# Kernel optimization log

Hardware: AMD Instinct MI355X
Metric: run time of the kernel (lower is better)

Reference implementation:

```python
"""Hybrid parallel-head-group backbone block for a diffusion / flow-matching generator.

Inputs:
  x      (BATCH, SEQ, D_MODEL)      noisy latent tokens (flattened GRID_W-wide latent grid)
  c      (BATCH, D_MODEL)           per-sample conditioning vector (timestep + pooled condition)
  ctx    (BATCH, CTX_LEN, D_MODEL)  context tokens (un-noised prefix, no grid / no position)
  c_ctx  (D_MODEL,)                 learned constant conditioning vector for context tokens
  per-layer parameters stacked on a leading DEPTH axis.
Output:
  latent stream (BATCH, SEQ, D_MODEL) after DEPTH layers.

Each layer: adaLN-modulated pre-RMSNorm -> one combined input projection whose columns are
partitioned into four head groups (MLA attention, GQA attention with 2-D axial rotary,
chunked gMLP spatial gating, 2-D Fourier mixing), each branch multiplied by its own SiLU
gate path, concatenated and sent through one output projection, added to the residual with
the adaLN gate. Context tokens run through the same weights (modulated by c_ctx) and read
only context; latent tokens read latent + context keys in one softmax.
"""
import jax, jax.numpy as jnp
from jax import lax

D_MODEL = 1024
BATCH = 16
SEQ = 2048
DEPTH = 2

GRID_W = 64
CTX_LEN = 256
BRANCH_W = D_MODEL // 4
D_MIX = 4 * BRANCH_W

MLA_V_DIM = 64
MLA_HEADS = BRANCH_W // MLA_V_DIM
MLA_NOPE_DIM = 64
MLA_ROPE_DIM = 32
MLA_QK_DIM = MLA_NOPE_DIM + MLA_ROPE_DIM
MLA_Q_RANK = 192
MLA_KV_RANK = 128

GQA_HEAD_DIM = 64
GQA_HEADS = BRANCH_W // GQA_HEAD_DIM
GQA_KV_HEADS = GQA_HEADS // 2

CHUNK = 128
CM_GROUPS = 4
CM_GDIM = BRANCH_W // CM_GROUPS

FNET_GROUPS = 4

Q_BLOCK = 128
ROPE_THETA = 10000.0
EPS = 1e-6

IN_SPLITS = (
    MLA_Q_RANK, MLA_KV_RANK, MLA_ROPE_DIM, BRANCH_W,
    GQA_HEADS * GQA_HEAD_DIM, GQA_KV_HEADS * GQA_HEAD_DIM, GQA_KV_HEADS * GQA_HEAD_DIM, BRANCH_W,
    BRANCH_W, BRANCH_W, BRANCH_W,
    BRANCH_W, BRANCH_W,
)
IN_WIDTH = sum(IN_SPLITS)
SPLIT_IDX = tuple(sum(IN_SPLITS[: i + 1]) for i in range(len(IN_SPLITS) - 1))


def rmsnorm(x, g):
    xf = x.astype(jnp.float32)
    y = xf * lax.rsqrt(jnp.mean(xf * xf, axis=-1, keepdims=True) + EPS)
    return (y * g.astype(jnp.float32)).astype(x.dtype)


def layernorm(x, g, b):
    xf = x.astype(jnp.float32)
    mu = jnp.mean(xf, axis=-1, keepdims=True)
    var = jnp.mean(jnp.square(xf - mu), axis=-1, keepdims=True)
    y = (xf - mu) * lax.rsqrt(var + EPS)
    return (y * g.astype(jnp.float32) + b.astype(jnp.float32)).astype(x.dtype)


def rope_1d(x, pos):
    d = x.shape[-1]
    inv = ROPE_THETA ** (-jnp.arange(0, d, 2, dtype=jnp.float32) / d)
    ang = pos.astype(jnp.float32)[:, None] * inv[None, :]
    cos = jnp.concatenate([jnp.cos(ang), jnp.cos(ang)], -1)[:, None, :]
    sin = jnp.concatenate([jnp.sin(ang), jnp.sin(ang)], -1)[:, None, :]
    xf = x.astype(jnp.float32)
    rot = jnp.concatenate([-xf[..., d // 2:], xf[..., : d // 2]], -1)
    return (xf * cos + rot * sin).astype(x.dtype)


def axial_rope(x, row, col):
    half = x.shape[-1] // 2
    return jnp.concatenate([rope_1d(x[..., :half], row), rope_1d(x[..., half:], col)], -1)


def attend(q, k, v):
    B, S, H, dk = q.shape
    Hk, dv = k.shape[2], v.shape[-1]
    G = H // Hk
    scale = dk ** -0.5
    nb = S // Q_BLOCK
    qb = q.reshape(B, nb, Q_BLOCK, Hk, G, dk).transpose(1, 0, 2, 3, 4, 5)

    def block(qblk):
        s = jnp.einsum("bqkgd,blkd->bkgql", qblk, k).astype(jnp.float32) * scale
        pr = jax.nn.softmax(s, axis=-1).astype(v.dtype)
        return jnp.einsum("bkgql,blkd->bqkgd", pr, v)

    out = lax.map(block, qb)
    return out.transpose(1, 0, 2, 3, 4, 5).reshape(B, S, H * dv)


def attn_features(parts, p, row, col):
    cq, ckv, kr = parts[0], parts[1], parts[2]
    q2, k2, v2 = parts[4], parts[5], parts[6]
    B, S, _ = cq.shape
    q1 = (rmsnorm(cq, p["mla_q_norm"]) @ p["mla_w_uq"]).reshape(B, S, MLA_HEADS, MLA_QK_DIM)
    kv = (rmsnorm(ckv, p["mla_kv_norm"]) @ p["mla_w_ukv"]).reshape(B, S, MLA_HEADS, MLA_NOPE_DIM + MLA_V_DIM)
    k_nope, v1 = kv[..., :MLA_NOPE_DIM], kv[..., MLA_NOPE_DIM:]
    k_rope = jnp.broadcast_to(kr[:, :, None, :], (B, S, MLA_HEADS, MLA_ROPE_DIM))
    k1 = jnp.concatenate([k_nope, k_rope], -1)
    q1 = rmsnorm(q1, p["mla_qn"])
    k1 = rmsnorm(k1, p["mla_kn"])
    q2 = rmsnorm(q2.reshape(B, S, GQA_HEADS, GQA_HEAD_DIM), p["gqa_qn"])
    k2 = rmsnorm(k2.reshape(B, S, GQA_KV_HEADS, GQA_HEAD_DIM), p["gqa_kn"])
    v2 = v2.reshape(B, S, GQA_KV_HEADS, GQA_HEAD_DIM)
    if row is not None:
        q1 = jnp.concatenate([q1[..., :MLA_NOPE_DIM], axial_rope(q1[..., MLA_NOPE_DIM:], row, col)], -1)
        k1 = jnp.concatenate([k1[..., :MLA_NOPE_DIM], axial_rope(k1[..., MLA_NOPE_DIM:], row, col)], -1)
        q2 = axial_rope(q2, row, col)
        k2 = axial_rope(k2, row, col)
    return q1, k1, v1, q2, k2, v2


def chunk_mlp(u, v, p):
    B, S, W = v.shape
    vn = layernorm(v, p["cm_ln_g"], p["cm_ln_b"]).reshape(B, S // CHUNK, CHUNK, CM_GROUPS, CM_GDIM)
    s = jnp.einsum("gpq,bnqgc->bnpgc", p["cm_w_s"], vn) + p["cm_b_s"].T[:, :, None]
    return u * s.reshape(B, S, W)


def fourier(f, w_f):
    B, S, W = f.shape
    ff = f.astype(jnp.float32).reshape(B, S, FNET_GROUPS, W // FNET_GROUPS)
    y = jnp.fft.fft2(ff, axes=(1, 3), norm="ortho").real.astype(f.dtype).reshape(B, S, W)
    return y @ w_f


def merge(parts, att_a, att_b, p):
    ga, gb, u, vc, gc, f, gd = parts[3], parts[7], parts[8], parts[9], parts[10], parts[11], parts[12]
    ya = att_a * jax.nn.silu(ga)
    yb = att_b * jax.nn.silu(gb)
    yc = chunk_mlp(u, vc, p) * jax.nn.silu(gc)
    yd = fourier(f, p["fnet_w"]) * jax.nn.silu(gd)
    return jnp.concatenate([ya, yb, yc, yd], -1) @ p["w_out"]


def layer(x, ctx, c, c_ctx, p, row, col, update_ctx):
    sh, sc, gt = jnp.split(jax.nn.silu(c) @ p["w_mod"] + p["b_mod"], 3, axis=-1)
    shc, scc, gtc = jnp.split(jax.nn.silu(c_ctx) @ p["w_mod"] + p["b_mod"], 3, axis=-1)
    hx = rmsnorm(x, p["norm_g"]) * (1.0 + sc[:, None, :]) + sh[:, None, :]
    hc = rmsnorm(ctx, p["norm_g"]) * (1.0 + scc) + shc
    px = jnp.split(hx @ p["w_in"], SPLIT_IDX, axis=-1)
    pc = jnp.split(hc @ p["w_in"], SPLIT_IDX, axis=-1)
    qa_x, ka_x, va_x, qb_x, kb_x, vb_x = attn_features(px, p, row, col)
    qa_c, ka_c, va_c, qb_c, kb_c, vb_c = attn_features(pc, p, None, None)
    att_a = attend(qa_x, jnp.concatenate([ka_x, ka_c], 1), jnp.concatenate([va_x, va_c], 1))
    att_b = attend(qb_x, jnp.concatenate([kb_x, kb_c], 1), jnp.concatenate([vb_x, vb_c], 1))
    x_new = x + gt[:, None, :] * merge(px, att_a, att_b, p)
    if update_ctx:
        att_ac = attend(qa_c, ka_c, va_c)
        att_bc = attend(qb_c, kb_c, vb_c)
        ctx = ctx + gtc * merge(pc, att_ac, att_bc, p)
    return x_new, ctx


def setup_inputs(seed: int = 0) -> dict:
    key = jax.random.key(seed)
    ks = jax.random.split(key, 24)
    f32 = jnp.float32

    def nrm(k, shape, scale):
        return jax.random.normal(k, shape, f32) * scale

    def gain(k, shape):
        return 1.0 + 0.02 * jax.random.normal(k, shape, f32)

    L, D = DEPTH, D_MODEL
    return {
        "x": nrm(ks[0], (BATCH, SEQ, D), 1.0),
        "c": nrm(ks[1], (BATCH, D), 1.0),
        "ctx": nrm(ks[2], (BATCH, CTX_LEN, D), 1.0),
        "c_ctx": nrm(ks[3], (D,), 1.0),
        "norm_g": gain(ks[4], (L, D)),
        "w_mod": nrm(ks[5], (L, D, 3 * D), 0.5 * D ** -0.5),
        "b_mod": nrm(ks[6], (L, 3 * D), 0.02),
        "w_in": nrm(ks[7], (L, D, IN_WIDTH), D ** -0.5),
        "mla_q_norm": gain(ks[8], (L, MLA_Q_RANK)),
        "mla_w_uq": nrm(ks[9], (L, MLA_Q_RANK, MLA_HEADS * MLA_QK_DIM), MLA_Q_RANK ** -0.5),
        "mla_kv_norm": gain(ks[10], (L, MLA_KV_RANK)),
        "mla_w_ukv": nrm(ks[11], (L, MLA_KV_RANK, MLA_HEADS * (MLA_NOPE_DIM + MLA_V_DIM)), MLA_KV_RANK ** -0.5),
        "mla_qn": gain(ks[12], (L, MLA_QK_DIM)),
        "mla_kn": gain(ks[13], (L, MLA_QK_DIM)),
        "gqa_qn": gain(ks[14], (L, GQA_HEAD_DIM)),
        "gqa_kn": gain(ks[15], (L, GQA_HEAD_DIM)),
        "cm_ln_g": gain(ks[16], (L, BRANCH_W)),
        "cm_ln_b": nrm(ks[17], (L, BRANCH_W), 0.02),
        "cm_w_s": nrm(ks[18], (L, CM_GROUPS, CHUNK, CHUNK), CHUNK ** -0.5),
        "cm_b_s": gain(ks[19], (L, CM_GROUPS, CHUNK)),
        "fnet_w": nrm(ks[20], (L, BRANCH_W, BRANCH_W), BRANCH_W ** -0.5),
        "w_out": nrm(ks[21], (L, D_MIX, D), D_MIX ** -0.5),
    }


def reference(x, c, ctx, c_ctx, norm_g, w_mod, b_mod, w_in, mla_q_norm, mla_w_uq, mla_kv_norm,
              mla_w_ukv, mla_qn, mla_kn, gqa_qn, gqa_kn, cm_ln_g, cm_ln_b, cm_w_s, cm_b_s,
              fnet_w, w_out):
    S = x.shape[1]
    ROWS = S // GRID_W
    row = jnp.repeat(jnp.arange(ROWS, dtype=jnp.int32), GRID_W)
    col = jnp.tile(jnp.arange(GRID_W, dtype=jnp.int32), ROWS)
    for l in range(DEPTH):
        p = dict(norm_g=norm_g[l], w_mod=w_mod[l], b_mod=b_mod[l], w_in=w_in[l],
                 mla_q_norm=mla_q_norm[l], mla_w_uq=mla_w_uq[l], mla_kv_norm=mla_kv_norm[l],
                 mla_w_ukv=mla_w_ukv[l], mla_qn=mla_qn[l], mla_kn=mla_kn[l],
                 gqa_qn=gqa_qn[l], gqa_kn=gqa_kn[l], cm_ln_g=cm_ln_g[l], cm_ln_b=cm_ln_b[l],
                 cm_w_s=cm_w_s[l], cm_b_s=cm_b_s[l], fnet_w=fnet_w[l], w_out=w_out[l])
        x, ctx = layer(x, ctx, c, c_ctx, p, row, col, l < DEPTH - 1)
    return x
```

## Files before the change

### kernel.hip

```cpp
#include <hip/hip_runtime.h>
#include <hip/hip_cooperative_groups.h>
#include <stdint.h>
#include <stdio.h>
namespace cg = cooperative_groups;

#ifndef PER_PHASE_LAUNCH
#define PER_PHASE_LAUNCH 0
#endif

#define DI __device__ __forceinline__
DI int otid() { int t = threadIdx.x; asm volatile("" : "+v"(t)); return t; }
typedef unsigned short bf16_t;
using bf16x8 = __attribute__((ext_vector_type(8))) short;
using f32x16 = __attribute__((ext_vector_type(16))) float;
using f32x4  = __attribute__((ext_vector_type(4))) float;
using f32x2  = __attribute__((ext_vector_type(2))) float;
using u32x4  = __attribute__((ext_vector_type(4))) unsigned;
using u32x2  = __attribute__((ext_vector_type(2))) unsigned;
typedef __bf16 bf16x2_t __attribute__((ext_vector_type(2)));

constexpr int NB = 16, SEQ = 2048, CL = 256, T = 2304, D = 1024, M = NB * T, NIN = 2656, NINP = 2816;
constexpr int O_CQ = 0, O_CKV = 192, O_KR = 320, O_GA = 352, O_Q2 = 608, O_K2 = 864, O_V2 = 992, O_GB = 1120,
              O_U = 1376, O_V = 1632, O_GC = 1888, O_F = 2144, O_GD = 2400;
constexpr int NTHR = 512;
// ... 369 lines not shown
    if (!STATIC) {
      float mx = s0[0];
#pragma unroll
      for (int e = 1; e < 16; ++e) mx = fmaxf(mx, s0[e]);
      mx = fmaxf(mx, __shfl_xor(mx, 32));
      if (!__all(mx <= m_run + 8.f)) {
        const float m_new = fmaxf(m_run, mx);
        const float alpha = __builtin_amdgcn_exp2f(m_run - m_new);
        m_run = m_new; l_run *= alpha;
#pragma unroll
        for (int d = 0; d < 2; ++d)
#pragma unroll
          for (int e = 0; e < 16; ++e) o[d][e] *= alpha;
      }
    }
#pragma unroll
    for (int ks = 0; ks < NQS; ++ks) s1 = MFMA32(kf[1][ks], qf[ks], s1);
    {
      float ps = 0.f;
#pragma unroll
      for (int e = 0; e < 16; ++e) { float p = STATIC ? __builtin_amdgcn_exp2f(s0[e]) : __builtin_amdgcn_exp2f(s0[e] - m_run); s0[e] = p; ps += p; }
      l_run += ps;
    }
    if (!STATIC) {
      float mx = s1[0];
#pragma unroll
      for (int e = 1; e < 16; ++e) mx = fmaxf(mx, s1[e]);
      mx = fmaxf(mx, __shfl_xor(mx, 32));
      if (!__all(mx <= m_run + 8.f)) {
        const float m_new = fmaxf(m_run, mx);
        const float alpha = __builtin_amdgcn_exp2f(m_run - m_new);
        m_run = m_new; l_run *= alpha;
#pragma unroll
        for (int e = 0; e < 16; ++e) s0[e] *= alpha;
#pragma unroll
        for (int d = 0; d < 2; ++d)
#pragma unroll
          for (int e = 0; e < 16; ++e) o[d][e] *= alpha;
      }
    }
#pragma unroll
    for (int s2 = 0; s2 < 2; ++s2) {
      u32x4 pw = {cvtpk(s0[8 * s2], s0[8 * s2 + 1]), cvtpk(s0[8 * s2 + 2], s0[8 * s2 + 3]), cvtpk(s0[8 * s2 + 4], s0[8 * s2 + 5]), cvtpk(s0[8 * s2 + 6], s0[8 * s2 + 7])};
      bf16x8 pf = __builtin_bit_cast(bf16x8, pw);
#pragma unroll
      for (int d = 0; d < 2; ++d) o[d] = MFMA32(__builtin_bit_cast(bf16x8, vw[0][s2][d]), pf, o[d]);
    }
    {
      float ps = 0.f;
#pragma unroll
      for (int e = 0; e < 16; ++e) { float p = STATIC ? __builtin_amdgcn_exp2f(s1[e]) : __builtin_amdgcn_exp2f(s1[e] - m_run); s1[e] = p; ps += p; }
      l_run += ps;
    }
#pragma unroll
    for (int s2 = 0; s2 < 2; ++s2) {
      u32x4 pw = {cvtpk(s1[8 * s2], s1[8 * s2 + 1]), cvtpk(s1[8 * s2 + 2], s1[8 * s2 + 3]), cvtpk(s1[8 * s2 + 4], s1[8 * s2 + 5]), cvtpk(s1[8 * s2 + 6], s1[8 * s2 + 7])};
      bf16x8 pf = __builtin_bit_cast(bf16x8, pw);
#pragma unroll
      for (int d = 0; d < 2; ++d) o[d] = MFMA32(__builtin_bit_cast(bf16x8, vw[1][s2][d]), pf, o[d]);
    }
    if (more) {
      char* nxt = lds + ((j + 1) & 1) * BUF;
#pragma unroll
      for (int i = 0; i < NKC; ++i) *(u32x4*)(nxt + koffl[i]) = rk[i];
#pragma unroll
      for (int i = 0; i < 2; ++i) { u32x2 a = {rv[i].x, rv[i].y}, b = {rv[i].z, rv[i].w}; *(u32x2*)(nxt + voffl + i * 32 * VSTR) = a; *(u32x2*)(nxt + voffl + i * 32 * VSTR + 8) = b; }
    }
    __syncthreads();
  }
  const float lt = l_run + __shfl_xor(l_run, 32);
  const float inv = 1.f / lt;
  const size_t rq = (size_t)(32 * w + l31);
#pragma unroll
  for (int d = 0; d < 2; ++d)
#pragma unroll
    for (int q = 0; q < 4; ++q) {
      const int dv = 32 * d + 8 * q + 4 * h;
      f32x4 g = unpack4(*(const u32x2*)(Pg + rq * NIN + dv));
      f32x4 v = {o[d][4 * q] * inv * silu(g[0]), o[d][4 * q + 1] * inv * silu(g[1]), o[d][4 * q + 2] * inv * silu(g[2]), o[d][4 * q + 3] * inv * silu(g[3])};
      *(u32x2*)(Yg + rq * 1024 + dv) = pack4(v);
    }
}

DI void xpose_cvt(const float* __restrict__ src, bf16_t* __restrict__ dst, int K, int N, int Npad, bool perm_kv, size_t gtid, size_t gstride) {
  const size_t total = (size_t)Npad * (K >> 3);
#pragma nounroll
  for (size_t i = gtid; i < total; i += gstride) {
    const int n = (int)(i % Npad), kb = (int)(i / Npad);
    float v[8];
#pragma unroll
    for (int e = 0; e < 8; ++e) v[e] = (n < N) ? src[(size_t)(8 * kb + e) * N + n] : 0.f;
    int row = n;
    if (perm_kv) { const int hh = n >> 7, wv = n & 127; row = (wv < 64) ? (64 * hh + wv) : (256 + 64 * hh + (wv - 64)); }
    u32x4 o = {cvtpk(v[0], v[1]), cvtpk(v[2], v[3]), cvtpk(v[4], v[5]), cvtpk(v[6], v[7])};
    *(u32x4*)(dst + (size_t)row * K + 8 * kb) = o;
  }
}

DI void phase0(KP p, char* lds) {
  unsigned char* ws = p->ws; asm volatile("" : "+s"(ws));
  const int tid = otid();
  const size_t gtid = (size_t)blockIdx.x * NTHR + tid, gstride = (size_t)gridDim.x * NTHR;
  for (int l = 0; l < 2; ++l) {
    xpose_cvt(p->w_in + (size_t)l * 1024 * NIN, (bf16_t*)(ws + WS_WIN) + (size_t)l * NINP * 1024, 1024, NIN, NINP, false, gtid, gstride);
    xpose_cvt(p->mla_w_uq + (size_t)l * 192 * 384, (bf16_t*)(ws + WS_WUQ) + (size_t)l * 384 * 192, 192, 384, 384, false, gtid, gstride);
    xpose_cvt(p->mla_w_ukv + (size_t)l * 128 * 512, (bf16_t*)(ws + WS_WUKV) + (size_t)l * 512 * 128, 128, 512, 512, true, gtid, gstride);
    xpose_cvt(p->fnet_w + (size_t)l * 256 * 256, (bf16_t*)(ws + WS_WF) + (size_t)l * 256 * 256, 256, 256, 256, false, gtid, gstride);
    xpose_cvt(p->w_out + (size_t)l * 1024 * 1024, (bf16_t*)(ws + WS_WOUT) + (size_t)l * 1024 * 1024, 1024, 1024, 1024, false, gtid, gstride);
  }
  {
    const float* src = p->cm_w_s; bf16_t* dst = (bf16_t*)(ws + WS_WS);
    for (size_t i = gtid; i < (size_t)2 * 4 * 128 * 128 / 8; i += gstride) {
      f32x4 a = *(const f32x4*)(src + i * 8), b = *(const f32x4*)(src + i * 8 + 4);
      u32x4 o = {cvtpk(a[0], a[1]), cvtpk(a[2], a[3]), cvtpk(b[0], b[1]), cvtpk(b[2], b[3])};
      *(u32x4*)(dst + i * 8) = o;
    }
  }
  {
    bf16_t* dl = (bf16_t*)(ws + WS_DLAT);
#pragma nounroll
    for (size_t i = gtid; i < (size_t)2048 * 256; i += gstride) {
      const int sp = (int)(i >> 8), k8 = (int)(i & 255) * 8;
      float v[8];
#pragma unroll
      for (int e = 0; e < 8; ++e) { const int k = k8 + e, s = (k <= 1024) ? k : k - 1024; const int ph = (sp * s) & 2047; const float a = (float)ph * (1.f / 1024.f); v[e] = (k <= 1024) ? cospif(a) : -sinpif(a); }
      u32x4 o = {cvtpk(v[0], v[1]), cvtpk(v[2], v[3]), cvtpk(v[4], v[5]), cvtpk(v[6], v[7])};
      *(u32x4*)(dl + (size_t)sp * 2048 + k8) = o;
    }
    bf16_t* dc = (bf16_t*)(ws + WS_DCTX);
    for (size_t i = gtid; i < (size_t)256 * 64; i += gstride) {
      const int sp = (int)(i >> 6), k8 = (int)(i & 63) * 8;
      float v[8];
#pragma unroll
      for (int e = 0; e < 8; ++e) { const int k = k8 + e, s = k & 255; const int ph = (sp * s) & 255; const float a = (float)ph * (1.f / 128.f); v[e] = (k < 256) ? cospif(a) : -sinpif(a); }
      u32x4 o = {cvtpk(v[0], v[1]), cvtpk(v[2], v[3]), cvtpk(v[4], v[5]), cvtpk(v[6], v[7])};
      *(u32x4*)(dc + (size_t)sp * 512 + k8) = o;
    }
    bf16_t* cm = (bf16_t*)(ws + WS_CM);
    for (size_t i = gtid; i < (size_t)128 * 64; i += gstride) {
      const int n = (int)(i >> 6), c = (int)(i & 63);
      const int ph = (c * (n & 63)) & 63; const float a = (float)ph * (1.f / 32.f);
      cm[i] = f2bf((n < 64) ? cospif(a) : sinpif(a));
    }
    float* rg = (float*)(ws + WS_ROPG);
    for (size_t i = gtid; i < 64 * 16; i += gstride) {
      const int pos = (int)(i >> 4), j = (int)(i & 15);
      const float inv = powf(10000.f, -(float)j / 16.f); float sn, cs; sincosf((float)pos * inv, &sn, &cs);
      rg[2 * i] = cs; rg[2 * i + 1] = sn;
    }
    if (blockIdx.x == 0 && tid < 4) {
      const int l = tid >> 1, isb = tid & 1; const int d = isb ? 64 : 96;
      const float* gq = (isb ? p->gqa_qn : p->mla_qn) + l * d; const float* gk = (isb ? p->gqa_kn : p->mla_kn) + l * d;
      float mq = 0.f, mk = 0.f;
      for (int i = 0; i < d; ++i) { mq = fmaxf(mq, fabsf(gq[i])); mk = fmaxf(mk, fabsf(gk[i])); }
      ((float*)(ws + WS_SBND))[l * 2 + isb] = sqrtf((float)d) * mq * mk * 1.4426950408889634f;
    }
    float* rm = (float*)(ws + WS_ROPM);
    for (size_t i = gtid; i < 64 * 8; i += gstride) {
      const int pos = (int)(i >> 3), j = (int)(i & 7);
      const float inv = powf(10000.f, -(float)j / 8.f); float sn, cs; sincosf((float)pos * inv, &sn, &cs);
      rm[2 * i] = cs; rm[2 * i + 1] = sn;
    }
  }
  const int hb = tid >> 8, tq = tid & 255;
  float* sl = (float*)(lds + hb * HALF_LDS);
  float* mod = (float*)(ws + WS_MOD);
// ... 276 lines not shown
DI void phase_feat_c(KP p, int l) {
  unsigned char* ws = p->ws; asm volatile("" : "+s"(ws));
  const bf16_t* P = (const bf16_t*)(ws + WS_P);
  const bf16_t* q1r = (const bf16_t*)(ws + WS_R1 + R1_Q1R);
  const bf16_t* krw = (const bf16_t*)(ws + WS_R1 + R1_KR);
  bf16_t* QA = (bf16_t*)(ws + WS_QA); bf16_t* KA = (bf16_t*)(ws + WS_KA);
  const float* rm = (const float*)(ws + WS_ROPM);
  const int tid = otid(); const int lane = tid & 63, u = lane & 15, sub = lane >> 4;
  const int gw = blockIdx.x * (NTHR / 64) + (tid >> 6), nw = gridDim.x * (NTHR / 64);
  {
    const bf16_t* FT = (const bf16_t*)(ws + WS_FT); bf16_t* FTF = (bf16_t*)(ws + WS_FTF);
    for (int task = gw; task < NB * 256 * 4; task += nw) {
      const int row = task >> 2, k8 = (task & 3) * 512 + lane * 8;
      const bf16_t* fr = FT + (size_t)row * 4096;
      const bool cosp = k8 < 1024;
      const int f0 = cosp ? k8 : 2048 + (k8 - 1024);
      const int mi = cosp ? 2048 - k8 : 4096 - (k8 - 1024);
      const u32x4 fw = *(const u32x4*)(fr + f0), ml = *(const u32x4*)(fr + mi - 8);
      const float m0v = bflo((unsigned)fr[(mi < 4096) ? mi : 4095]);
      const float f[8] = {bflo(fw.x), bfhi(fw.x), bflo(fw.y), bfhi(fw.y), bflo(fw.z), bfhi(fw.z), bflo(fw.w), bfhi(fw.w)};
      const float mr[8] = {m0v, bfhi(ml.w), bflo(ml.w), bfhi(ml.z), bflo(ml.z), bfhi(ml.y), bflo(ml.y), bfhi(ml.x)};
      float v[8];
#pragma unroll
      for (int e = 0; e < 8; ++e) {
        const int k = k8 + e;
        if (k < 1024) v[e] = f[e] + ((k == 0) ? 0.f : mr[e]);
        else if (k == 1024) v[e] = bflo((unsigned)fr[1024]);
        else v[e] = f[e] - mr[e];
      }
      u32x4 o = {cvtpk(v[0], v[1]), cvtpk(v[2], v[3]), cvtpk(v[4], v[5]), cvtpk(v[6], v[7])};
      *(u32x4*)(FTF + (size_t)row * 2048 + k8) = o;
    }
  }
#pragma unroll 2
  for (int task = gw; task < M / 4; task += nw) {
    const int r = task * 4 + sub; const int b = r / T, t = r % T;
    const unsigned krp = *(const unsigned*)(P + (size_t)r * NIN + O_KR + 2 * u);
#pragma unroll
    for (int hh = 0; hh < 8; ++hh) {
      const bool isq = hh < 4; const int hd = hh & 3;
      f32x4 v; float ra, rb;
      if (isq) {
        v = unpack4(*(const u32x2*)(q1r + (size_t)r * 384 + 96 * hd + 4 * u));
        const unsigned rr = *(const unsigned*)(q1r + (size_t)r * 384 + 96 * hd + 64 + 2 * u); ra = bflo(rr); rb = bfhi(rr);
      } else {
        v = unpack4(*(const u32x2*)(krw + (size_t)r * 256 + 64 * hd + 4 * u));
        ra = bflo(krp); rb = bfhi(krp);
      }
      float ss = red16(v[0] * v[0] + v[1] * v[1] + v[2] * v[2] + v[3] * v[3] + ra * ra + rb * rb);
      const float rs = rsqrtf(ss * (1.f / 96.f) + 1e-6f);
      const float* gn = (isq ? p->mla_qn : p->mla_kn) + l * 96;
      f32x4 g = *(const f32x4*)(gn + 4 * u); f32x2 g2 = *(const f32x2*)(gn + 64 + 2 * u);
#pragma unroll
      for (int e = 0; e < 4; ++e) v[e] = v[e] * rs * g[e];
      ra = ra * rs * g2[0]; rb = rb * rs * g2[1];
      if (t < SEQ) rope2(ra, rb, u, t, rm);
      if (isq) {
        const float cq = 1.4426950408889634f / __builtin_sqrtf(96.f);
#pragma unroll
        for (int e = 0; e < 4; ++e) v[e] *= cq;
        ra *= cq; rb *= cq;
      }
      bf16_t* dst = (isq ? QA : KA) + (((size_t)b * 4 + hd) * T + t) * 96;
      *(u32x2*)(dst + 4 * u) = pack4(v);
      *(unsigned*)(dst + 64 + 2 * u) = cvtpk(ra, rb);
    }
  }
}

DI void phase_mix(KP p, int l, char* lds) {
  unsigned char* ws = p->ws; asm volatile("" : "+s"(ws));
  const bf16_t* P = (const bf16_t*)(ws + WS_P);
  bf16_t* Y = (bf16_t*)(ws + WS_R1);
  bf16_t* YD = (bf16_t*)(ws + WS_YD);
  const bf16_t* QA = (const bf16_t*)(ws + WS_QA); const bf16_t* KA = (const bf16_t*)(ws + WS_KA); const bf16_t* VAT = (const bf16_t*)(ws + WS_VAT);
  const bf16_t* QB = (const bf16_t*)(ws + WS_QB); const bf16_t* KB = (const bf16_t*)(ws + WS_KB); const bf16_t* VBT = (const bf16_t*)(ws + WS_VBT);
  const bf16_t* FTF = (const bf16_t*)(ws + WS_FTF); const bf16_t* FTC = (const bf16_t*)(ws + WS_FTC);
  const bf16_t* DL = (const bf16_t*)(ws + WS_DLAT); const bf16_t* DC = (const bf16_t*)(ws + WS_DCTX);
  const bf16_t* vnT = (const bf16_t*)(ws + WS_VNT);
  const bf16_t* wsb = (const bf16_t*)(ws + WS_WS) + (size_t)l * 4 * 128 * 128;
  const bool upd = (l == 0);
  const float sbA = ((const float*)(ws + WS_SBND))[l * 2], sbB = ((const float*)(ws + WS_SBND))[l * 2 + 1];
  const int xcd = blockIdx.x & 7, lb = 2 * (blockIdx.x >> 3) + __builtin_amdgcn_readfirstlane(otid() >> 8), nlb = 2 * (gridDim.x >> 3);
  const int nDL = 64, nA = 128, nB = 128, nDC = upd ? 8 : 0, nAc = upd ? 16 : 0, nBc = upd ? 16 : 0, nCM = 144, nFN = upd ? 72 : 64;
  const int e0 = nDL, e1 = e0 + nA, e2 = e1 + nB, e3 = e2 + nDC, e4 = e3 + nAc, e5 = e4 + nBc, e6 = e5 + nCM, e7 = e6 + nFN;
  unsigned* cnt = (unsigned*)(ws + WS_CNT) + l * 288;
  const bf16_t* wf = (const bf16_t*)(ws + WS_WF) + (size_t)l * 256 * 256;
  const int tid0 = otid() & 255;
  for (int it = lb; it < e7; it += nlb) {
    if (it >= e6) {
      const int i2 = it - e6; const int mpb = upd ? 18 : 16; const int mloc = i2 >> 1, nt = i2 & 1;
      const int mt = (2 * xcd + mloc / mpb) * 18 + (mloc % mpb);
      if (tid0 == 0) {
        unsigned sp = 0;
        while (__hip_atomic_load(&cnt[mt], __ATOMIC_RELAXED, __HIP_MEMORY_SCOPE_AGENT) < 2u) { __builtin_amdgcn_s_sleep(2); if (++sp > (1u << 24)) break; }
        __builtin_amdgcn_fence(__ATOMIC_ACQUIRE, "agent");
        asm volatile("s_waitcnt vmcnt(0)" ::: "memory");
      }
      __syncthreads();
      const int m0 = mt * 128, n0 = nt * 128;
      gemm_tile(YD + (size_t)m0 * 256, 256, wf + (size_t)n0 * 256, 256, 256, lds, [&](int m, int n, f32x4 v) {
        const size_t r = (size_t)m0 + m;
        f32x4 gd = unpack4(*(const u32x2*)(P + r * NIN + O_GD + n0 + n));
        f32x4 o = {v[0] * silu(gd[0]), v[1] * silu(gd[1]), v[2] * silu(gd[2]), v[3] * silu(gd[3])};
        *(u32x2*)(Y + r * 1024 + 768 + n0 + n) = pack4(o); });
      continue;
    }
    if (it < e0 || (it >= e2 && it < e3)) {
      const bool isl = it < e0; const int i2 = isl ? it : it - e2;
      int b, mt, nt, K; const bf16_t* Ap; const bf16_t* Bp; float sc; size_t rbase;
      if (isl) { b = 2 * xcd + (i2 >> 5); mt = (i2 >> 1) & 15; nt = i2 & 1; K = 2048; Ap = DL + (size_t)mt * 128 * 2048; Bp = FTF + ((size_t)b * 256 + nt * 128) * 2048; sc = 0.00276213586f; rbase = (size_t)b * T + mt * 128; }
      else { b = 2 * xcd + (i2 >> 2); mt = (i2 >> 1) & 1; nt = i2 & 1; K = 512; Ap = DC + (size_t)mt * 128 * 512; Bp = FTC + ((size_t)b * 256 + nt * 128) * 512; sc = 0.0078125f; rbase = (size_t)b * T + SEQ + mt * 128; }
      bf16_t* yo = YD + rbase * 256 + nt * 128;
      gemm_tile(Ap, K, Bp, K, K, lds, [&](int m, int n, f32x4 v) {
        f32x4 o = {v[0] * sc, v[1] * sc, v[2] * sc, v[3] * sc};
        *(u32x2*)(yo + (size_t)m * 256 + n) = pack4(o); });
      asm volatile("s_waitcnt vmcnt(0)" ::: "memory");
      __syncthreads();
      if (tid0 == 0) {
        __builtin_amdgcn_fence(__ATOMIC_RELEASE, "agent");
        asm volatile("s_waitcnt vmcnt(0)" ::: "memory");
        __hip_atomic_fetch_add(&cnt[b * 18 + (isl ? mt : 16 + mt)], 1u, __ATOMIC_RELAXED, __HIP_MEMORY_SCOPE_AGENT);
      }
    } else if (it < e1 || (it >= e3 && it < e4)) {
      const bool isl = it < e1; const int i2 = isl ? it - e0 : it - e3;
      int b, hd, q0, k0, nk;
      if (isl) { b = 2 * xcd + (i2 >> 6); hd = (i2 >> 4) & 3; q0 = (i2 & 15) * 128; k0 = 0; nk = T; }
      else { b = 2 * xcd + (i2 >> 3); hd = (i2 >> 1) & 3; q0 = SEQ + (i2 & 1) * 128; k0 = SEQ; nk = CL; }
      const size_t r0 = (size_t)b * T + q0; const size_t bh = (size_t)b * 4 + hd;
      if (sbA <= 30.f) attn_item<96, true>(QA + (bh * T + q0) * 96, KA + (bh * T + k0) * 96, VAT + bh * 64 * T + k0, nk, lds,
                    P + r0 * NIN + O_GA + 64 * hd, Y + r0 * 1024 + 64 * hd, sbA);
      else attn_item<96, false>(QA + (bh * T + q0) * 96, KA + (bh * T + k0) * 96, VAT + bh * 64 * T + k0, nk, lds,
                    P + r0 * NIN + O_GA + 64 * hd, Y + r0 * 1024 + 64 * hd, 0.f);
    } else if (it < e2 || (it >= e4 && it < e5)) {
      const bool isl = it < e2; const int i2 = isl ? it - e1 : it - e4;
      int b, hd, q0, k0, nk;
      if (isl) { b = 2 * xcd + (i2 >> 6); hd = (i2 >> 4) & 3; q0 = (i2 & 15) * 128; k0 = 0; nk = T; }
      else { b = 2 * xcd + (i2 >> 3); hd = (i2 >> 1) & 3; q0 = SEQ + (i2 & 1) * 128; k0 = SEQ; nk = CL; }
      const size_t r0 = (size_t)b * T + q0; const size_t bh = (size_t)b * 4 + hd, bk = (size_t)b * 2 + (hd >> 1);
      if (sbB <= 30.f) attn_item<64, true>(QB + (bh * T + q0) * 64, KB + (bk * T + k0) * 64, VBT + bk * 64 * T + k0, nk, lds,
                    P + r0 * NIN + O_GB + 64 * hd, Y + r0 * 1024 + 256 + 64 * hd, sbB);
      else attn_item<64, false>(QB + (bh * T + q0) * 64, KB + (bk * T + k0) * 64, VBT + bk * 64 * T + k0, nk, lds,
                    P + r0 * NIN + O_GB + 64 * hd, Y + r0 * 1024 + 256 + 64 * hd, 0.f);
    } else {
      const int i2 = it - e5; const int bl = i2 / 72, rem = i2 % 72; const int chl = rem >> 2, g = rem & 3;
      const int ch = (2 * xcd + bl) * 18 + chl;
      if (!upd && chl >= 16) continue;
      const float* bs = p->cm_b_s + ((size_t)l * 4 + g) * 128;
      const bf16_t* Pr = P + (size_t)ch * 128 * NIN + 64 * g; bf16_t* Yr = Y + (size_t)ch * 128 * 1024 + 512 + 64 * g;
      gemm_tile(wsb + (size_t)g * 128 * 128, 128, vnT + ((size_t)ch * 256 + 64 * g) * 128, 128, 128, lds, [&](int m, int n, f32x4 v) {
        if (n < 64) {
          const float bias = bs[m];
          f32x4 uu = unpack4(*(const u32x2*)(Pr + (size_t)m * NIN + O_U + n)), gc = unpack4(*(const u32x2*)(Pr + (size_t)m * NIN + O_GC + n));
          f32x4 o;
#pragma unroll
          for (int e = 0; e < 4; ++e) o[e] = uu[e] * (v[e] + bias) * silu(gc[e]);
          *(u32x2*)(Yr + (size_t)m * 1024 + n) = pack4(o);
        } });
    }
  }
}

DI void phase_outproj(KP p, int l, char* lds) {
  unsigned char* ws = p->ws; asm volatile("" : "+s"(ws));
  const bf16_t* Y = (const bf16_t*)(ws + WS_R1);
  const bf16_t* wo = (const bf16_t*)(ws + WS_WOUT) + (size_t)l * 1024 * 1024;
  const float* mod = (const float*)(ws + WS_MOD) + (size_t)l * 17 * 3072;
  const float* xl = (l == 0) ? p->x : p->out;
  float* ctx1 = (float*)(ws + WS_CTX1);
  const int xcd = blockIdx.x & 7, lb = blockIdx.x >> 3, nlb = gridDim.x >> 3, hb = __builtin_amdgcn_readfirstlane(otid() >> 8);
  const int nsm = (l == 0) ? 16 : 0;
  for (int j = lb; j < 64; j += nlb) {
    {
      const int mi = j >> 2, nt = j & 3;
      const int bb = 2 * xcd + (mi >> 3), tt = mi & 7;
      const int m0 = (bb * 9 + tt) * 256, n0 = nt * 256;
      const float* src = xl + ((size_t)bb * SEQ + tt * 256) * 1024;
      float* dst = p->out + ((size_t)bb * SEQ + tt * 256) * 1024;
      const float* gt = mod + (size_t)bb * 3072 + 2048;
      gemm256(Y + (size_t)m0 * 1024, 1024, wo + (size_t)n0 * 1024, 1024, 1024, lds, [&](int m, int n, f32x4 v) {
        const size_t o = (size_t)m * 1024 + n0 + n;
        f32x4 xv = __builtin_nontemporal_load((const f32x4*)(src + o)), g = *(const f32x4*)(gt + n0 + n);
        f32x4 r = {xv[0] + g[0] * v[0], xv[1] + g[1] * v[1], xv[2] + g[2] * v[2], xv[3] + g[3] * v[3]};
        __builtin_nontemporal_store(r, (f32x4*)(dst + o)); });
    }
  }
  for (int j = lb; j < nsm; j += nlb) {
    {
      const int item = 2 * j + hb; const int bb = 2 * xcd + (item >> 4), m128 = (item >> 3) & 1, nt = item & 7;
      const int m0 = (bb * 18 + 16 + m128) * 128, n0 = nt * 128;
      const float* src = p->ctx + ((size_t)bb * CL + m128 * 128) * 1024;
      float* dst = ctx1 + ((size_t)bb * CL + m128 * 128) * 1024;
      const float* gt = mod + (size_t)16 * 3072 + 2048;
      gemm_tile(Y + (size_t)m0 * 1024, 1024, wo + (size_t)n0 * 1024, 1024, 1024, lds, [&](int m, int n, f32x4 v) {
        const size_t o = (size_t)m * 1024 + n0 + n;
        f32x4 xv = *(const f32x4*)(src + o), g = *(const f32x4*)(gt + n0 + n);
        f32x4 r = {xv[0] + g[0] * v[0], xv[1] + g[1] * v[1], xv[2] + g[2] * v[2], xv[3] + g[3] * v[3]};
        *(f32x4*)(dst + o) = r; });
    }
  }
}

__global__ void __launch_bounds__(NTHR, 2) fwd_megakernel(Params p_byval) {
  KP p = (KP)__builtin_amdgcn_kernarg_segment_ptr();
  extern __shared__ __attribute__((aligned(16))) char lds[];
  cg::grid_group grid = cg::this_grid();
  uint4* xbw = (uint4*)(lds + LDS_MAIN);
  if (threadIdx.x == 0) *xbw = make_uint4(0u, 0u, 0u, 0u);
  __syncthreads();
  XcdBarrier xb = xcd_barrier_post((unsigned*)(p->ws + WS_BAR), (volatile LAS unsigned*)xbw);
  if (p->ph_hi < p->ph_lo) grid.sync();
  (void)p_byval;
  for (int ph = p->ph_lo; ph < p->ph_hi; ++ph) {
    asm volatile("" : "+s"(p));
    if (ph == 0) phase0(p, lds);
    else {
      const int l = (ph - 1) / 7, s = (ph - 1) % 7;
      switch (s) {
        case 0: phase_norm(p, l); break;
        case 1: phase_inproj(p, l, lds); break;
        case 2: phase_feat_a(p, l, lds); break;
        case 3: phase_feat_b(p, l, lds); break;
        case 4: phase_feat_c(p, l); break;
        case 5: phase_mix(p, l, lds); break;
        default: phase_outproj(p, l, lds); break;
      }
// ... 37 lines not shown
```

Baseline: 2.072 ms.

## Run attention as 256-query whole-block items before other mix work

Adds an attention variant in which all eight waves of a 512-thread block cooperate on a 256-query tile, instead of two independent half-block workers each handling 128 queries. Attention items are pulled out of the shared work list and run in a separate leading loop with their own indexing, followed by a block barrier, before the remaining DFT, gMLP and FNet items. The aim is to halve the number of K/V tile loads per query and to load each K/V tile into LDS with the whole block. In exchange, the number of attention items halves, and the ordering with the other branches is now fixed, which may reduce load balancing and overlap across the phase.

```diff
diff --git a/kernel.hip b/kernel.hip
--- a/kernel.hip
+++ b/kernel.hip
@@ -475,6 +475,152 @@
     }
 }
 
+template <int DQK, bool STATIC>
+DI void attn_item8(const bf16_t* __restrict__ Q, const bf16_t* __restrict__ Kp, const bf16_t* __restrict__ Vt, int nkeys, char* lds,
+                  const bf16_t* __restrict__ Pg, bf16_t* __restrict__ Yg  , float mfix) {
+  constexpr int KSTR = DQK * 2 + 16, VSTR = 136, KCH = DQK / 8, NKC = (64 * KCH + 511) / 512, NQS = DQK / 16;
+  constexpr int KBUF = 64 * KSTR, BUF = KBUF + 64 * VSTR;
+  const int tid = otid();
+  const int lane = tid & 63, w = tid >> 6, l31 = lane & 31, h = lane >> 5;
+  bf16x8 qf[NQS];
+#pragma unroll
+  for (int ks = 0; ks < NQS; ++ks) qf[ks] = *(const bf16x8*)(Q + (size_t)(32 * w + l31) * DQK + 16 * ks + 8 * h);
+  f32x16 o[2];
+#pragma unroll
+  for (int d = 0; d < 2; ++d)
+#pragma unroll
+    for (int e = 0; e < 16; ++e) o[d][e] = 0.f;
+  float m_run = STATIC ? mfix : -1e30f, l_run = 0.f;
+  u32x4 rk[NKC], rv[1];
+  int koffg[NKC], koffl[NKC];
+#pragma unroll
+  for (int i = 0; i < NKC; ++i) { const int c = tid + 512 * i; const int key = c / KCH, part = c % KCH; koffg[i] = (c < 64 * KCH) ? c * 8 : 0; koffl[i] = (c < 64 * KCH) ? key * KSTR + part * 16 : -1; }
+  const int vdv0 = tid >> 3, vpart = tid & 7;
+  const bf16_t* vg = Vt + (size_t)vdv0 * T + vpart * 8;
+  const int voffl = KBUF + vdv0 * VSTR + vpart * 16;
+  const int nt = nkeys >> 6;
+#pragma unroll
+  for (int i = 0; i < NKC; ++i) rk[i] = *(const u32x4*)(Kp + koffg[i]);
+#pragma unroll
+  for (int i = 0; i < 1; ++i) rv[i] = *(const u32x4*)(vg + (size_t)i * 32 * T);
+#pragma unroll
+  for (int i = 0; i < NKC; ++i) if (koffl[i] >= 0) *(u32x4*)(lds + koffl[i]) = rk[i];
+#pragma unroll
+  for (int i = 0; i < 1; ++i) { u32x2 a = {rv[i].x, rv[i].y}, b = {rv[i].z, rv[i].w}; *(u32x2*)(lds + voffl + i * 32 * VSTR) = a; *(u32x2*)(lds + voffl + i * 32 * VSTR + 8) = b; }
+  __syncthreads();
+  for (int j = 0; j < nt; ++j) {
+    char* cur = lds + (j & 1) * BUF;
+    const bool more = (j + 1 < nt);
+    if (more) {
+#pragma unroll
+      for (int i = 0; i < NKC; ++i) rk[i] = *(const u32x4*)(Kp + (size_t)(j + 1) * 64 * DQK + koffg[i]);
+#pragma unroll
+      for (int i = 0; i < 1; ++i) rv[i] = *(const u32x4*)(vg + (size_t)i * 32 * T + (j + 1) * 64);
+    }
+    f32x16 s0, s1;
+    bf16x8 kf[2][NQS];
+#pragma unroll
+    for (int kb = 0; kb < 2; ++kb)
+#pragma unroll
+      for (int ks = 0; ks < NQS; ++ks) kf[kb][ks] = *(const bf16x8*)(cur + (32 * kb + l31) * KSTR + (2 * ks + h) * 16);
+    u32x4 vw[2][2][2];
+#pragma unroll
+    for (int kb = 0; kb < 2; ++kb)
+#pragma unroll
+      for (int s2 = 0; s2 < 2; ++s2)
+#pragma unroll
+        for (int d = 0; d < 2; ++d) {
+          const char* vp = cur + KBUF + (32 * d + l31) * VSTR + (32 * kb + 16 * s2 + 4 * h) * 2;
+          u32x2 v0 = *(const u32x2*)vp, v1 = *(const u32x2*)(vp + 16);
+          u32x4 t4 = {v0.x, v0.y, v1.x, v1.y}; vw[kb][s2][d] = t4;
+        }
+#pragma unroll
+    for (int e = 0; e < 16; ++e) { s0[e] = STATIC ? -mfix : 0.f; s1[e] = STATIC ? -mfix : 0.f; }
+#pragma unroll
+    for (int ks = 0; ks < NQS; ++ks) s0 = MFMA32(kf[0][ks], qf[ks], s0);
+    if (!STATIC) {
+      float mx = s0[0];
+#pragma unroll
+      for (int e = 1; e < 16; ++e) mx = fmaxf(mx, s0[e]);
+      mx = fmaxf(mx, __shfl_xor(mx, 32));
+      if (!__all(mx <= m_run + 8.f)) {
+        const float m_new = fmaxf(m_run, mx);
+        const float alpha = __builtin_amdgcn_exp2f(m_run - m_new);
+        m_run = m_new; l_run *= alpha;
+#pragma unroll
+        for (int d = 0; d < 2; ++d)
+#pragma unroll
+          for (int e = 0; e < 16; ++e) o[d][e] *= alpha;
+      }
+    }
+#pragma unroll
+    for (int ks = 0; ks < NQS; ++ks) s1 = MFMA32(kf[1][ks], qf[ks], s1);
+    {
+      float ps = 0.f;
+#pragma unroll
+      for (int e = 0; e < 16; ++e) { float p = STATIC ? __builtin_amdgcn_exp2f(s0[e]) : __builtin_amdgcn_exp2f(s0[e] - m_run); s0[e] = p; ps += p; }
+      l_run += ps;
+    }
+    if (!STATIC) {
+      float mx = s1[0];
+#pragma unroll
+      for (int e = 1; e < 16; ++e) mx = fmaxf(mx, s1[e]);
+      mx = fmaxf(mx, __shfl_xor(mx, 32));
+      if (!__all(mx <= m_run + 8.f)) {
+        const float m_new = fmaxf(m_run, mx);
+        const float alpha = __builtin_amdgcn_exp2f(m_run - m_new);
+        m_run = m_new; l_run *= alpha;
+#pragma unroll
+        for (int e = 0; e < 16; ++e) s0[e] *= alpha;
+#pragma unroll
+        for (int d = 0; d < 2; ++d)
+#pragma unroll
+          for (int e = 0; e < 16; ++e) o[d][e] *= alpha;
+      }
+    }
+#pragma unroll
+    for (int s2 = 0; s2 < 2; ++s2) {
+      u32x4 pw = {cvtpk(s0[8 * s2], s0[8 * s2 + 1]), cvtpk(s0[8 * s2 + 2], s0[8 * s2 + 3]), cvtpk(s0[8 * s2 + 4], s0[8 * s2 + 5]), cvtpk(s0[8 * s2 + 6], s0[8 * s2 + 7])};
+      bf16x8 pf = __builtin_bit_cast(bf16x8, pw);
+#pragma unroll
+      for (int d = 0; d < 2; ++d) o[d] = MFMA32(__builtin_bit_cast(bf16x8, vw[0][s2][d]), pf, o[d]);
+    }
+    {
+      float ps = 0.f;
+#pragma unroll
+      for (int e = 0; e < 16; ++e) { float p = STATIC ? __builtin_amdgcn_exp2f(s1[e]) : __builtin_amdgcn_exp2f(s1[e] - m_run); s1[e] = p; ps += p; }
+      l_run += ps;
+    }
+#pragma unroll
+    for (int s2 = 0; s2 < 2; ++s2) {
+      u32x4 pw = {cvtpk(s1[8 * s2], s1[8 * s2 + 1]), cvtpk(s1[8 * s2 + 2], s1[8 * s2 + 3]), cvtpk(s1[8 * s2 + 4], s1[8 * s2 + 5]), cvtpk(s1[8 * s2 + 6], s1[8 * s2 + 7])};
+      bf16x8 pf = __builtin_bit_cast(bf16x8, pw);
+#pragma unroll
+      for (int d = 0; d < 2; ++d) o[d] = MFMA32(__builtin_bit_cast(bf16x8, vw[1][s2][d]), pf, o[d]);
+    }
+    if (more) {
+      char* nxt = lds + ((j + 1) & 1) * BUF;
+#pragma unroll
+      for (int i = 0; i < NKC; ++i) if (koffl[i] >= 0) *(u32x4*)(nxt + koffl[i]) = rk[i];
+#pragma unroll
+      for (int i = 0; i < 1; ++i) { u32x2 a = {rv[i].x, rv[i].y}, b = {rv[i].z, rv[i].w}; *(u32x2*)(nxt + voffl + i * 32 * VSTR) = a; *(u32x2*)(nxt + voffl + i * 32 * VSTR + 8) = b; }
+    }
+    __syncthreads();
+  }
+  const float lt = l_run + __shfl_xor(l_run, 32);
+  const float inv = 1.f / lt;
+  const size_t rq = (size_t)(32 * w + l31);
+#pragma unroll
+  for (int d = 0; d < 2; ++d)
+#pragma unroll
+    for (int q = 0; q < 4; ++q) {
+      const int dv = 32 * d + 8 * q + 4 * h;
+      f32x4 g = unpack4(*(const u32x2*)(Pg + rq * NIN + dv));
+      f32x4 v = {o[d][4 * q] * inv * silu(g[0]), o[d][4 * q + 1] * inv * silu(g[1]), o[d][4 * q + 2] * inv * silu(g[2]), o[d][4 * q + 3] * inv * silu(g[3])};
+      *(u32x2*)(Yg + rq * 1024 + dv) = pack4(v);
+    }
+}
+
 DI void xpose_cvt(const float* __restrict__ src, bf16_t* __restrict__ dst, int K, int N, int Npad, bool perm_kv, size_t gtid, size_t gstride) {
   const size_t total = (size_t)Npad * (K >> 3);
 #pragma nounroll
@@ -917,10 +1063,29 @@
   const bool upd = (l == 0);
   const float sbA = ((const float*)(ws + WS_SBND))[l * 2], sbB = ((const float*)(ws + WS_SBND))[l * 2 + 1];
   const int xcd = blockIdx.x & 7, lb = 2 * (blockIdx.x >> 3) + __builtin_amdgcn_readfirstlane(otid() >> 8), nlb = 2 * (gridDim.x >> 3);
-  const int nDL = 64, nA = 128, nB = 128, nDC = upd ? 8 : 0, nAc = upd ? 16 : 0, nBc = upd ? 16 : 0, nCM = 144, nFN = upd ? 72 : 64;
+  const int nDL = 64, nA = 0, nB = 0, nDC = upd ? 8 : 0, nAc = 0, nBc = 0, nCM = 144, nFN = upd ? 72 : 64;
   const int e0 = nDL, e1 = e0 + nA, e2 = e1 + nB, e3 = e2 + nDC, e4 = e3 + nAc, e5 = e4 + nBc, e6 = e5 + nCM, e7 = e6 + nFN;
   unsigned* cnt = (unsigned*)(ws + WS_CNT) + l * 288;
   const bf16_t* wf = (const bf16_t*)(ws + WS_WF) + (size_t)l * 256 * 256;
+  {
+    const int lbw = blockIdx.x >> 3, nlbw = gridDim.x >> 3;
+    const int nW = upd ? 144 : 128;
+    for (int it = lbw; it < nW; it += nlbw) {
+      const bool isA = (it < 64) || (it >= 128 && it < 136);
+      int b, hd, q0, k0, nk;
+      if (it < 128) { const int i2 = it & 63; b = 2 * xcd + (i2 >> 5); hd = (i2 >> 3) & 3; q0 = (i2 & 7) * 256; k0 = 0; nk = T; }
+      else { const int i2 = (it - 128) & 7; b = 2 * xcd + (i2 >> 2); hd = i2 & 3; q0 = SEQ; k0 = SEQ; nk = CL; }
+      const size_t r0 = (size_t)b * T + q0; const size_t bh = (size_t)b * 4 + hd, bk = (size_t)b * 2 + (hd >> 1);
+      if (isA) {
+        if (sbA <= 30.f) attn_item8<96, true>(QA + (bh * T + q0) * 96, KA + (bh * T + k0) * 96, VAT + bh * 64 * T + k0, nk, lds, P + r0 * NIN + O_GA + 64 * hd, Y + r0 * 1024 + 64 * hd, sbA);
+        else attn_item8<96, false>(QA + (bh * T + q0) * 96, KA + (bh * T + k0) * 96, VAT + bh * 64 * T + k0, nk, lds, P + r0 * NIN + O_GA + 64 * hd, Y + r0 * 1024 + 64 * hd, 0.f);
+      } else {
+        if (sbB <= 30.f) attn_item8<64, true>(QB + (bh * T + q0) * 64, KB + (bk * T + k0) * 64, VBT + bk * 64 * T + k0, nk, lds, P + r0 * NIN + O_GB + 64 * hd, Y + r0 * 1024 + 256 + 64 * hd, sbB);
+        else attn_item8<64, false>(QB + (bh * T + q0) * 64, KB + (bk * T + k0) * 64, VBT + bk * 64 * T + k0, nk, lds, P + r0 * NIN + O_GB + 64 * hd, Y + r0 * 1024 + 256 + 64 * hd, 0.f);
+      }
+    }
+    __syncthreads();
+  }
   const int tid0 = otid() & 255;
   for (int it = lb; it < e7; it += nlb) {
     if (it >= e6) {
@@ -957,26 +1122,6 @@
         asm volatile("s_waitcnt vmcnt(0)" ::: "memory");
         __hip_atomic_fetch_add(&cnt[b * 18 + (isl ? mt : 16 + mt)], 1u, __ATOMIC_RELAXED, __HIP_MEMORY_SCOPE_AGENT);
       }
-    } else if (it < e1 || (it >= e3 && it < e4)) {
-      const bool isl = it < e1; const int i2 = isl ? it - e0 : it - e3;
-      int b, hd, q0, k0, nk;
-      if (isl) { b = 2 * xcd + (i2 >> 6); hd = (i2 >> 4) & 3; q0 = (i2 & 15) * 128; k0 = 0; nk = T; }
-      else { b = 2 * xcd + (i2 >> 3); hd = (i2 >> 1) & 3; q0 = SEQ + (i2 & 1) * 128; k0 = SEQ; nk = CL; }
-      const size_t r0 = (size_t)b * T + q0; const size_t bh = (size_t)b * 4 + hd;
-      if (sbA <= 30.f) attn_item<96, true>(QA + (bh * T + q0) * 96, KA + (bh * T + k0) * 96, VAT + bh * 64 * T + k0, nk, lds,
-                    P + r0 * NIN + O_GA + 64 * hd, Y + r0 * 1024 + 64 * hd, sbA);
-      else attn_item<96, false>(QA + (bh * T + q0) * 96, KA + (bh * T + k0) * 96, VAT + bh * 64 * T + k0, nk, lds,
-                    P + r0 * NIN + O_GA + 64 * hd, Y + r0 * 1024 + 64 * hd, 0.f);
-    } else if (it < e2 || (it >= e4 && it < e5)) {
-      const bool isl = it < e2; const int i2 = isl ? it - e1 : it - e4;
-      int b, hd, q0, k0, nk;
-      if (isl) { b = 2 * xcd + (i2 >> 6); hd = (i2 >> 4) & 3; q0 = (i2 & 15) * 128; k0 = 0; nk = T; }
-      else { b = 2 * xcd + (i2 >> 3); hd = (i2 >> 1) & 3; q0 = SEQ + (i2 & 1) * 128; k0 = SEQ; nk = CL; }
-      const size_t r0 = (size_t)b * T + q0; const size_t bh = (size_t)b * 4 + hd, bk = (size_t)b * 2 + (hd >> 1);
-      if (sbB <= 30.f) attn_item<64, true>(QB + (bh * T + q0) * 64, KB + (bk * T + k0) * 64, VBT + bk * 64 * T + k0, nk, lds,
-                    P + r0 * NIN + O_GB + 64 * hd, Y + r0 * 1024 + 256 + 64 * hd, sbB);
-      else attn_item<64, false>(QB + (bh * T + q0) * 64, KB + (bk * T + k0) * 64, VBT + bk * 64 * T + k0, nk, lds,
-                    P + r0 * NIN + O_GB + 64 * hd, Y + r0 * 1024 + 256 + 64 * hd, 0.f);
     } else {
       const int i2 = it - e5; const int bl = i2 / 72, rem = i2 % 72; const int chl = rem >> 2, g = rem & 3;
       const int ch = (2 * xcd + bl) * 18 + chl;
```

Measured after the change: 2.028 ms. 1.02x faster.
